# Performance work log

Hardware: AMD Instinct MI355X
Metric: run time of the kernel (lower is better)

Reference implementation:

```python
import math
import jax
import jax.numpy as jnp
from jax import lax

D_MODEL = 1024
BATCH = 8
SEQ = 4096
DEPTH = 4

GRID_W = 64
EPS = 1e-6

S5_WIDTH = D_MODEL // 2
S5_GROUP = 16
S5_GROUPS = S5_WIDTH // S5_GROUP
S5_STATE = 64
S5_MAX_RE = -1e-4

HEAD_DIM = 64
N_Q_HEADS = (D_MODEL // 2) // HEAD_DIM
N_KV_HEADS = 2
Q_PER_KV = N_Q_HEADS // N_KV_HEADS
ATTN_WIDTH = N_Q_HEADS * HEAD_DIM
KV_WIDTH = N_KV_HEADS * HEAD_DIM
ROPE_AXIS_DIM = HEAD_DIM // 2
ROPE_FREQS = ROPE_AXIS_DIM // 2
ROPE_BASE = 10000.0
Q_BLOCK = 128

HYB_IN = S5_WIDTH + ATTN_WIDTH + 2 * KV_WIDTH
HYB_OUT = S5_WIDTH + ATTN_WIDTH

LRU_WIDTH = D_MODEL
LRU_HEADS = 16
LRU_BLOCK = LRU_WIDTH // LRU_HEADS
CONV_WIDTH = 4
CONV_LEFT = 2
LRU_C = 8.0

D_FF = 4 * D_MODEL

N_EVEN = (DEPTH + 1) // 2
N_ODD = DEPTH // 2


def rms_norm(x, w):
    xf = x.astype(jnp.float32)
    y = xf * lax.rsqrt(jnp.mean(xf * xf, axis=-1, keepdims=True) + EPS)
    return (y * w.astype(jnp.float32)).astype(x.dtype)


def _linear_combine(e1, e2):
    a1, b1 = e1
    a2, b2 = e2
    return a1 * a2, a2 * b1 + b2


def _complex_linear_combine(e1, e2):
    ar1, ai1, br1, bi1 = e1
    ar2, ai2, br2, bi2 = e2
    return (ar1 * ar2 - ai1 * ai2,
            ar1 * ai2 + ai1 * ar2,
            ar2 * br1 - ai2 * bi1 + br2,
            ar2 * bi1 + ai2 * br1 + bi2)


def s5_mixer(u, lam_re, lam_im, log_dt, b_re, b_im, c_re, c_im, d, glu_w, glu_b):
    bsz, seq, _ = u.shape
    f32 = jnp.float32
    uf = u.astype(f32).reshape(bsz, seq, S5_GROUPS, S5_GROUP)
    y = uf * d.astype(f32).reshape(S5_GROUPS, S5_GROUP)
    for direction in range(2):
        lr = jnp.minimum(lam_re[direction].astype(f32), S5_MAX_RE)
        li = lam_im[direction].astype(f32)
        dt = jnp.exp(log_dt[direction].astype(f32))[:, None]
        mag = jnp.exp(lr * dt)
        abar_re = mag * jnp.cos(li * dt)
        abar_im = mag * jnp.sin(li * dt)
        den = lr * lr + li * li
        nr = abar_re - 1.0
        f_re = (nr * lr + abar_im * li) / den
        f_im = (abar_im * lr - nr * li) / den
        br = b_re[direction].astype(f32)
        bi = b_im[direction].astype(f32)
        bb_re = f_re[..., None] * br - f_im[..., None] * bi
        bb_im = f_re[..., None] * bi + f_im[..., None] * br
        bu_re = jnp.einsum("bsgc,gpc->bsgp", uf, bb_re)
        bu_im = jnp.einsum("bsgc,gpc->bsgp", uf, bb_im)
        a_shape = (1, seq, S5_GROUPS, S5_STATE)
        _, _, h_re, h_im = lax.associative_scan(
            _complex_linear_combine,
            (jnp.broadcast_to(abar_re, a_shape), jnp.broadcast_to(abar_im, a_shape), bu_re, bu_im),
            reverse=(direction == 1), axis=1)
        y = y + (jnp.einsum("bsgp,gcp->bsgc", h_re, c_re[direction].astype(f32))
                 - jnp.einsum("bsgp,gcp->bsgc", h_im, c_im[direction].astype(f32)))
    y = y.reshape(bsz, seq, S5_WIDTH)
    g = jax.nn.gelu(y)
    out = g * jax.nn.sigmoid(g @ glu_w.astype(f32) + glu_b.astype(f32))
    return out.astype(u.dtype)


def axial_rope_tables(seq):
    rows = seq // GRID_W
    row_idx = jnp.repeat(jnp.arange(rows, dtype=jnp.float32), GRID_W)
    col_idx = jnp.tile(jnp.arange(GRID_W, dtype=jnp.float32), rows)
    inv_freq = ROPE_BASE ** (-jnp.arange(ROPE_FREQS, dtype=jnp.float32) / ROPE_FREQS)
    ang = jnp.stack([row_idx[:, None] * inv_freq, col_idx[:, None] * inv_freq], axis=1)
    return jnp.cos(ang), jnp.sin(ang)


def apply_axial_rope(x, cos, sin):
    shp = x.shape
    xs = x.reshape(shp[0], shp[1], shp[2], 2, 2, ROPE_FREQS)
    x1, x2 = xs[..., 0, :], xs[..., 1, :]
    c = cos[None, :, None]
    s = sin[None, :, None]
    return jnp.stack([x1 * c - x2 * s, x2 * c + x1 * s], axis=-2).reshape(shp)


def axial_gqa(q, k, v, q_norm, k_norm, cos, sin):
    bsz, seq, _ = q.shape
    f32 = jnp.float32
    qf = rms_norm(q.astype(f32).reshape(bsz, seq, N_Q_HEADS, HEAD_DIM), q_norm)
    kf = rms_norm(k.astype(f32).reshape(bsz, seq, N_KV_HEADS, HEAD_DIM), k_norm)
    qf = apply_axial_rope(qf, cos, sin) * (HEAD_DIM ** -0.5)
    kf = apply_axial_rope(kf, cos, sin)
    vf = v.astype(f32).reshape(bsz, seq, N_KV_HEADS, HEAD_DIM)
    n_blk = seq // Q_BLOCK
    qb = qf.reshape(bsz, n_blk, Q_BLOCK, N_KV_HEADS, Q_PER_KV, HEAD_DIM).transpose(1, 0, 2, 3, 4, 5)

    def block(q_blk):
        s = jnp.einsum("bqkgd,bskd->bkgqs", q_blk, kf)
        p = jax.nn.softmax(s, axis=-1)
        return jnp.einsum("bkgqs,bskd->bqkgd", p, vf)

    o = lax.map(block, qb)
    o = o.transpose(1, 0, 2, 3, 4, 5).reshape(bsz, seq, ATTN_WIDTH)
    return o.astype(q.dtype)


def rglru_mixer(z, conv_w, conv_b, ra_w, ra_b, ix_w, ix_b, lam):
    bsz, seq, _ = z.shape
    f32 = jnp.float32
    zf = z.astype(f32)
    gate, xr = zf[..., :LRU_WIDTH], zf[..., LRU_WIDTH:]
    xc = lax.conv_general_dilated(
        xr, conv_w.astype(f32)[:, None, :], window_strides=(1,),
        padding=[(CONV_LEFT, CONV_WIDTH - 1 - CONV_LEFT)],
        dimension_numbers=("NWC", "WIO", "NWC"),
        feature_group_count=LRU_WIDTH) + conv_b.astype(f32)
    xb = xc.reshape(bsz, seq, LRU_HEADS, LRU_BLOCK)
    hs = []
    for direction in range(2):
        r = jax.nn.sigmoid(jnp.einsum("bshi,hij->bshj", xb, ra_w[direction].astype(f32)).reshape(bsz, seq, LRU_WIDTH)
                           + ra_b[direction].astype(f32))
        i = jax.nn.sigmoid(jnp.einsum("bshi,hij->bshj", xb, ix_w[direction].astype(f32)).reshape(bsz, seq, LRU_WIDTH)
                           + ix_b[direction].astype(f32))
        log_a = -LRU_C * r * jax.nn.softplus(-lam[direction].astype(f32))
        a = jnp.exp(log_a)
        b = jnp.sqrt(-jnp.expm1(2.0 * log_a)) * (i * xc)
        _, h = lax.associative_scan(_linear_combine, (a, b), reverse=(direction == 1), axis=1)
        hs.append(h)
    y = hs[0] + hs[1]
    return (y * jax.nn.gelu(gate)).astype(z.dtype)


def setup_inputs(seed: int = 0) -> dict:
    key = jax.random.key(seed)
    keys = iter(jax.random.split(key, 48))

    def normal(shape, std):
        return std * jax.random.normal(next(keys), shape, jnp.float32)

    def uniform(shape, lo, hi):
        return jax.random.uniform(next(keys), shape, jnp.float32, lo, hi)

    D = D_MODEL
    x = normal((BATCH, SEQ, D), 1.0)
    c = normal((BATCH, D), 1.0)
    norm_w = 1.0 + normal((DEPTH, 2, D), 0.02)
    ada_w = normal((DEPTH, D, 6 * D), 0.1 * D ** -0.5)
    gate_offset = jnp.tile(jnp.repeat(jnp.array([0.0, 0.0, 1.0], jnp.float32), D), 2)
    ada_b = normal((DEPTH, 6 * D), 0.02) + gate_offset
    mlp_w1 = normal((DEPTH, D, D_FF), D ** -0.5)
    mlp_w2 = normal((DEPTH, D_FF, D), D_FF ** -0.5)
    final_norm_w = 1.0 + normal((D,), 0.02)

    hyb_w_in = normal((N_EVEN, D, HYB_IN), D ** -0.5)
    s5_lam_re = -0.5 + normal((N_EVEN, 2, S5_GROUPS, S5_STATE), 0.01)
    s5_lam_im = jnp.pi * jnp.arange(S5_STATE, dtype=jnp.float32) + normal((N_EVEN, 2, S5_GROUPS, S5_STATE), 0.01)
    s5_log_dt = uniform((N_EVEN, 2, S5_GROUPS), math.log(1e-3), math.log(1e-1))
    s5_b_re = normal((N_EVEN, 2, S5_GROUPS, S5_STATE, S5_GROUP), (2 * S5_GROUP) ** -0.5)
    s5_b_im = normal((N_EVEN, 2, S5_GROUPS, S5_STATE, S5_GROUP), (2 * S5_GROUP) ** -0.5)
    s5_c_re = normal((N_EVEN, 2, S5_GROUPS, S5_GROUP, S5_STATE), S5_STATE ** -0.5)
    s5_c_im = normal((N_EVEN, 2, S5_GROUPS, S5_GROUP, S5_STATE), S5_STATE ** -0.5)
    s5_d = normal((N_EVEN, S5_WIDTH), 1.0)
    s5_glu_w = normal((N_EVEN, S5_WIDTH, S5_WIDTH), S5_WIDTH ** -0.5)
    s5_glu_b = normal((N_EVEN, S5_WIDTH), 0.01)
    attn_q_norm = 1.0 + normal((N_EVEN, HEAD_DIM), 0.02)
    attn_k_norm = 1.0 + normal((N_EVEN, HEAD_DIM), 0.02)
    hyb_w_out = normal((N_EVEN, HYB_OUT, D), HYB_OUT ** -0.5)

    rec_w_in = normal((N_ODD, D, 2 * LRU_WIDTH), D ** -0.5)
    rec_conv_w = normal((N_ODD, CONV_WIDTH, LRU_WIDTH), CONV_WIDTH ** -0.5)
    rec_conv_b = normal((N_ODD, LRU_WIDTH), 0.01)
    rec_ra_w = normal((N_ODD, 2, LRU_HEADS, LRU_BLOCK, LRU_BLOCK), LRU_BLOCK ** -0.5)
    rec_ra_b = normal((N_ODD, 2, LRU_WIDTH), 0.01)
    rec_ix_w = normal((N_ODD, 2, LRU_HEADS, LRU_BLOCK, LRU_BLOCK), LRU_BLOCK ** -0.5)
    rec_ix_b = normal((N_ODD, 2, LRU_WIDTH), 0.01)
    a_c = uniform((N_ODD, 2, LRU_WIDTH), 0.9, 0.999)
    s = a_c ** (1.0 / LRU_C)
    rec_lam = jnp.log(s) - jnp.log1p(-s)
    rec_w_out = normal((N_ODD, LRU_WIDTH, D), LRU_WIDTH ** -0.5)

    return {"x": x, "c": c, "norm_w": norm_w, "ada_w": ada_w, "ada_b": ada_b,
            "mlp_w1": mlp_w1, "mlp_w2": mlp_w2, "final_norm_w": final_norm_w,
            "hyb_w_in": hyb_w_in, "s5_lam_re": s5_lam_re, "s5_lam_im": s5_lam_im,
            "s5_log_dt": s5_log_dt, "s5_b_re": s5_b_re, "s5_b_im": s5_b_im,
            "s5_c_re": s5_c_re, "s5_c_im": s5_c_im, "s5_d": s5_d,
            "s5_glu_w": s5_glu_w, "s5_glu_b": s5_glu_b,
            "attn_q_norm": attn_q_norm, "attn_k_norm": attn_k_norm, "hyb_w_out": hyb_w_out,
            "rec_w_in": rec_w_in, "rec_conv_w": rec_conv_w, "rec_conv_b": rec_conv_b,
            "rec_ra_w": rec_ra_w, "rec_ra_b": rec_ra_b, "rec_ix_w": rec_ix_w,
            "rec_ix_b": rec_ix_b, "rec_lam": rec_lam, "rec_w_out": rec_w_out}


def reference(x, c, norm_w, ada_w, ada_b, mlp_w1, mlp_w2, final_norm_w,
              hyb_w_in, s5_lam_re, s5_lam_im, s5_log_dt, s5_b_re, s5_b_im,
              s5_c_re, s5_c_im, s5_d, s5_glu_w, s5_glu_b,
              attn_q_norm, attn_k_norm, hyb_w_out,
              rec_w_in, rec_conv_w, rec_conv_b, rec_ra_w, rec_ra_b, rec_ix_w,
              rec_ix_b, rec_lam, rec_w_out):
    seq = x.shape[1]
    cos, sin = axial_rope_tables(seq)
    c_act = jax.nn.silu(c)
    h = x
    for layer in range(DEPTH):
        mod = (c_act @ ada_w[layer] + ada_b[layer])[:, None, :]
        sh1, sc1, g1, sh2, sc2, g2 = jnp.split(mod, 6, axis=-1)
        u = rms_norm(h, norm_w[layer, 0]) * (1.0 + sc1) + sh1
        if layer % 2 == 0:
            e = layer // 2
            z = u @ hyb_w_in[e]
            z_s5 = z[..., :S5_WIDTH]
            z_q = z[..., S5_WIDTH:S5_WIDTH + ATTN_WIDTH]
            z_k = z[..., S5_WIDTH + ATTN_WIDTH:S5_WIDTH + ATTN_WIDTH + KV_WIDTH]
            z_v = z[..., S5_WIDTH + ATTN_WIDTH + KV_WIDTH:]
            y_s5 = s5_mixer(z_s5, s5_lam_re[e], s5_lam_im[e], s5_log_dt[e], s5_b_re[e], s5_b_im[e],
                            s5_c_re[e], s5_c_im[e], s5_d[e], s5_glu_w[e], s5_glu_b[e])
            y_att = axial_gqa(z_q, z_k, z_v, attn_q_norm[e], attn_k_norm[e], cos, sin)
            mix = jnp.concatenate([y_s5, y_att], axis=-1) @ hyb_w_out[e]
        else:
# ... rest of the reference not shown
```

## Files before the change

kernel.hip:

```cpp
#include <hip/hip_runtime.h>
#include <hip/hip_bf16.h>
#include <hip/hip_cooperative_groups.h>
#include <cstdio>
#include <cstdint>
#include <cmath>
namespace cg = cooperative_groups;
__device__ __forceinline__ int otid() { int t = threadIdx.x; asm volatile("" : "+v"(t)); return t; }
__device__ __forceinline__ float shx(float v, int mask, int lane) { return __builtin_bit_cast(float, __builtin_amdgcn_ds_bpermute((lane ^ mask) << 2, __builtin_bit_cast(int, v))); }
namespace pg8 {
#define PG8_LAS __attribute__((address_space(3)))
typedef unsigned short bf16_t;
typedef short bf16x8 __attribute__((ext_vector_type(8)));
typedef float f32x4 __attribute__((ext_vector_type(4)));
typedef unsigned u32x4 __attribute__((ext_vector_type(4)));
constexpr int BM = 256, BK = 64, HALF = 128, HTB = HALF * BK * 2  , STAGE_BYTES = 8 * HTB, NXCD = 8, WGM = 8;

__host__ __device__ __forceinline__ int lds_byte(int r, int c) { const int st = (r >> 4) * 2 + (c >> 5), rr = r & 15, cc = c & 31, ob = rr * 64 + cc * 2; return st * 1024 + (ob ^ (((ob >> 9) & 1) << 5)); }
__host__ __device__ __forceinline__ void stage_rc(int b, int& R, int& C) { const int st = b / 1024, sb = b % 1024, swz = sb ^ (((sb >> 9) & 1) << 5); R = (st >> 1) * 16 + swz / 64; C = (st & 1) * 32 + (swz % 64) / 2; }
__host__ __device__ __forceinline__ int perm32(int rho) { const int n = rho >> 4, i = rho & 15; return 8 * (i >> 2) + 4 * n + (i & 3); }

struct Unit { int pm, pn; };
typedef unsigned u32x2 __attribute__((ext_vector_type(2)));
}
namespace pg8 {
// ... 549 lines not shown
    const double x = r * 0.0625, x2 = x * x;
    double sn = x * (1.0 + x2 * (-1.0 / 6.0 + x2 * (1.0 / 120.0 + x2 * (-1.0 / 5040.0 + x2 * (1.0 / 362880.0 + x2 * (-1.0 / 39916800.0 + x2 * (1.0 / 6227020800.0)))))));
    double cs = 1.0 + x2 * (-0.5 + x2 * (1.0 / 24.0 + x2 * (-1.0 / 720.0 + x2 * (1.0 / 40320.0 + x2 * (-1.0 / 3628800.0 + x2 * (1.0 / 479001600.0))))));
#pragma unroll
    for (int i = 0; i < 4; ++i) { const double c2 = cs * cs - sn * sn, s2 = 2.0 * cs * sn; cs = c2; sn = s2; }
    c = cs; s = sn;
}
__device__ __forceinline__ double dexp_small(double x) {
    const double y = x * (1.0 / 64.0);
    double e = 1.0 + y * (1.0 + y * (0.5 + y * (1.0 / 6.0 + y * (1.0 / 24.0 + y * (1.0 / 120.0 + y * (1.0 / 720.0 + y * (1.0 / 5040.0 + y * (1.0 / 40320.0))))))));
#pragma unroll
    for (int i = 0; i < 6; ++i) e = e * e;
    return e;
}

__device__ __forceinline__ void p0_transpose_item(const float* W, int K, int N, bf16_t* WT, LAS float* scr, int item, int lane) {
    const int nblk = N / 32, kb = item / nblk, nb = item % nblk, k0 = 64 * kb, n0 = 32 * nb;
#pragma unroll 8
    for (int i = 0; i < 32; ++i) { const int kk = 2 * i + (lane >> 5); scr[kk * 33 + (lane & 31)] = W[(size_t)(k0 + kk) * N + n0 + (lane & 31)]; }
    asm volatile("s_waitcnt lgkmcnt(0)" ::: "memory");
    const int c = lane & 7;
#pragma unroll
    for (int j = 0; j < 4; ++j) { const int n = (lane >> 3) + 8 * j; const LAS float* s = scr + (8 * c) * 33 + n;
        v4u o; o.x = pk2(s[0 * 33], s[1 * 33]); o.y = pk2(s[2 * 33], s[3 * 33]); o.z = pk2(s[4 * 33], s[5 * 33]); o.w = pk2(s[6 * 33], s[7 * 33]);
        *(v4u*)(WT + (size_t)(n0 + n) * K + k0 + 8 * c) = o; }
    asm volatile("s_waitcnt lgkmcnt(0)" ::: "memory");
}
__device__ __forceinline__ void skinny_gemm(const LAS float* Al, LAS float* red, const float* W, int ldw, int col0, float* out, int ldo, const float* bias, int tid) {
    const int wave = tid >> 6, lane = tid & 63;
    float acc[8];
#pragma unroll
    for (int b = 0; b < 8; ++b) acc[b] = 0.f;
    const float* wp = W + (size_t)(128 * wave) * ldw + col0 + lane;
#pragma unroll 8
    for (int k = 0; k < 128; ++k) {
        const float w = wp[(size_t)k * ldw];
#pragma unroll
        for (int b = 0; b < 8; ++b) acc[b] += Al[b * 1024 + 128 * wave + k] * w;
    }
#pragma unroll
    for (int b = 0; b < 8; ++b) red[(wave * 8 + b) * 64 + lane] = acc[b];
    __syncthreads();
    { const int b = tid >> 6; float s = 0.f;
#pragma unroll
      for (int w = 0; w < 8; ++w) s += red[(w * 8 + b) * 64 + lane];
      out[(size_t)b * ldo + col0 + lane] = s + (bias ? bias[col0 + lane] : 0.f); }
    __syncthreads();
}

__device__ __forceinline__ void s5_tables(int e, int g, const float* lam_re, const float* lam_im, const float* log_dt, const float* b_re, const float* b_im, const float* c_re, const float* c_im,
                                          bf16_t* TT, bf16_t* PT, f32x2* A32, LAS unsigned char* lds, int tid) {
    LAS f32x2* PW = (LAS f32x2*)lds;
    LAS f32x2* BB = PW + 2 * 64 * 33;
    LAS f32x2* CC = BB + 2 * 64 * 16;
    LAS float* KF = (LAS float*)(CC + 2 * 16 * 64);
    if (tid < 128) {
        const int d = tid >> 6, p = tid & 63;
        const int li_ = ((e * 2 + d) * 32 + g) * 64 + p;
        const double lr = (double)fminf(lam_re[li_], -1e-4f), li = (double)lam_im[li_];
        const double dt = dexp_small((double)log_dt[(e * 2 + d) * 32 + g] * 0.25); const double dt4 = (dt * dt) * (dt * dt);
        double ar1 = 1.0, ai1 = 0.0;
        for (int tau = 0; tau <= 32; ++tau) {
            const double mag = dexp_small((double)tau * lr * dt4);
            double c, s; dcis((double)tau * li * dt4, c, s);
            PW[(d * 64 + p) * 33 + tau] = mk2((float)(mag * c), (float)(mag * s));
            if (tau == 1) { ar1 = mag * c; ai1 = mag * s; }
            if (tau == 32) A32[(g * 2 + d) * 64 + p] = mk2((float)(mag * c), (float)(mag * s));
        }
        const double den = lr * lr + li * li, nr = ar1 - 1.0;
        const double fre = (nr * lr + ai1 * li) / den, fim = (ai1 * lr - nr * li) / den;
        for (int c = 0; c < 16; ++c) { const double br = (double)b_re[(size_t)li_ * 16 + c], bi = (double)b_im[(size_t)li_ * 16 + c];
            BB[(d * 64 + p) * 16 + c] = mk2((float)(fre * br - fim * bi), (float)(fre * bi + fim * br)); }
    }
#pragma unroll
    for (int i = 0; i < 4; ++i) { const int idx = tid + 512 * i; const int d = idx >> 10, r = idx & 1023;
        const size_t src = (size_t)((e * 2 + d) * 32 + g) * 1024 + r; CC[idx] = mk2(c_re[src], c_im[src]); }
    __syncthreads();
    {   const int d = tid >> 8, c = (tid >> 4) & 15, cp = tid & 15;
        float kacc[32];
#pragma unroll
        for (int t = 0; t < 32; ++t) kacc[t] = 0.f;
        for (int p = 0; p < 64; ++p) {
            const f32x2 cc = CC[(d * 16 + c) * 64 + p], bb = BB[(d * 64 + p) * 16 + cp];
            const float cbr = cc.x * bb.x - cc.y * bb.y, cbi = cc.x * bb.y + cc.y * bb.x;
#pragma unroll
            for (int t = 0; t < 32; ++t) { const f32x2 pw = PW[(d * 64 + p) * 33 + t]; kacc[t] += cbr * pw.x - cbi * pw.y; }
        }
#pragma unroll
        for (int t = 0; t < 32; ++t) KF[(d * 32 + t) * 256 + c * 16 + cp] = kacc[t];
    }
    __syncthreads();
    for (int i = 0; i < 64; ++i) {
        const int idx = tid + 512 * i, n = idx >> 6, ch = idx & 63, sl = ch >> 1, cp0 = (ch & 1) * 8, tl = n >> 4, c = n & 15;
        float v[8];
#pragma unroll
        for (int j = 0; j < 8; ++j) { float x = 0.f; if (tl >= sl) x += KF[(tl - sl) * 256 + c * 16 + cp0 + j]; if (sl >= tl) x += KF[(32 + sl - tl) * 256 + c * 16 + cp0 + j]; v[j] = x; }
        v4u o; o.x = pk2(v[0], v[1]); o.y = pk2(v[2], v[3]); o.z = pk2(v[4], v[5]); o.w = pk2(v[6], v[7]);
        *(v4u*)(TT + ((size_t)(g * 512 + n) * 768 + sl * 16 + cp0)) = o;
    }
    for (int i = 0; i < 32; ++i) {
        const int idx = tid + 512 * i, n = idx >> 5, ch = idx & 31, col0 = ch * 8, q = col0 >> 6, p0 = col0 & 63, d = q >> 1, tl = n >> 4, c = n & 15;
        const int tau = d == 0 ? tl + 1 : 32 - tl;
        float v[8];
#pragma unroll
        for (int j = 0; j < 8; ++j) { const f32x2 cc = CC[(d * 16 + c) * 64 + p0 + j], pw = PW[(d * 64 + p0 + j) * 33 + tau];
            const float wr_ = cc.x * pw.x - cc.y * pw.y, wi_ = cc.x * pw.y + cc.y * pw.x; v[j] = (q & 1) ? -wi_ : wr_; }
        v4u o; o.x = pk2(v[0], v[1]); o.y = pk2(v[2], v[3]); o.z = pk2(v[4], v[5]); o.w = pk2(v[6], v[7]);
        *(v4u*)(TT + ((size_t)(g * 512 + n) * 768 + 512 + col0)) = o;
    }
    for (int i = 0; i < 32; ++i) {
        const int idx = tid + 512 * i, n = idx >> 6, ch = idx & 63, sl = ch >> 1, cp0 = (ch & 1) * 8, d = n >> 7, ri = (n >> 6) & 1, p = n & 63;
        const int tau = d == 0 ? 31 - sl : sl;
        const f32x2 pw = PW[(d * 64 + p) * 33 + tau];
        float v[8];
#pragma unroll
        for (int j = 0; j < 8; ++j) { const f32x2 bb = BB[(d * 64 + p) * 16 + cp0 + j]; v[j] = ri ? (pw.x * bb.y + pw.y * bb.x) : (pw.x * bb.x - pw.y * bb.y); }
        v4u o; o.x = pk2(v[0], v[1]); o.y = pk2(v[2], v[3]); o.z = pk2(v[4], v[5]); o.w = pk2(v[6], v[7]);
        *(v4u*)(PT + ((size_t)(g * 256 + n) * 512 + sl * 16 + cp0)) = o;
    }
    __syncthreads();
}

__device__ __forceinline__ void rope_table(f32x2* gtab, int tid) {
    for (int idx = tid; idx < 1024; idx += NTHR) { const int pos = idx >> 4, f = idx & 15;
        const float invf = __builtin_amdgcn_exp2f(-(float)f * (13.287712379549449f / 16.0f));
        double c, s; dcis((double)((float)pos * invf), c, s); gtab[idx] = mk2((float)c, (float)s); }
}
__device__ __forceinline__ void qkprep_phase(bf16_t* Q, bf16_t* Kb, const float* qn, const float* kn, const f32x2* gtab, LAS unsigned char* lds, int tid, int gw, int ngw) {
    LAS f32x2* tab = (LAS f32x2*)lds;
    for (int idx = tid; idx < 1024; idx += NTHR) tab[idx] = gtab[idx];
    __syncthreads();
    const int lane = tid & 63, j = lane & 7;
    const int axis = j >> 2, fb = (j & 1) * 8; const bool second = (j & 2) != 0;
    const float C2 = 0.125f * 1.4426950408889634f;
    for (int it = gw; it < MTOK + MTOK / 4; it += ngw) {
        bf16_t* ptr; const float* nwp; int tok; float scale;
        if (it < MTOK) { tok = it; ptr = Q + (size_t)tok * 512 + lane * 8; nwp = qn; scale = C2; }
        else { tok = (it - MTOK) * 4 + (lane >> 4); ptr = Kb + (size_t)tok * 128 + (lane & 15) * 8; nwp = kn; scale = 1.0f; }
        const int s = tok & 4095, pos = axis == 0 ? (s >> 6) : (s & 63);
        const v4u raw = *(const v4u*)ptr;
        float x[8] = {bflo(raw.x), bfhi(raw.x), bflo(raw.y), bfhi(raw.y), bflo(raw.z), bfhi(raw.z), bflo(raw.w), bfhi(raw.w)};
        float ss = 0.f;
#pragma unroll
        for (int i = 0; i < 8; ++i) ss += x[i] * x[i];
        ss += shx(ss, 1, lane); ss += shx(ss, 2, lane); ss += shx(ss, 4, lane);
        const float rs = 1.0f / sqrtf(ss * (1.0f / 64.0f) + 1e-6f);
        const f32x4 w0 = *(const f32x4*)(nwp + j * 8), w1 = *(const f32x4*)(nwp + j * 8 + 4);
        float y[8], o[8];
#pragma unroll
        for (int i = 0; i < 8; ++i) y[i] = x[i] * rs * (i < 4 ? w0[i] : w1[i - 4]);
#pragma unroll
        for (int i = 0; i < 8; ++i) { const float pr = shx(y[i], 2, lane); const f32x2 cs = tab[pos * 16 + fb + i];
            o[i] = (second ? (y[i] * cs.x + pr * cs.y) : (y[i] * cs.x - pr * cs.y)) * scale; }
        v4u w; w.x = cvt_pk_bf16(o[0], o[1]); w.y = cvt_pk_bf16(o[2], o[3]); w.z = cvt_pk_bf16(o[4], o[5]); w.w = cvt_pk_bf16(o[6], o[7]);
        *(v4u*)ptr = w;
    }
}

__device__ __forceinline__ void s5_scan_phase(const float* E, bf16_t* AP, const f32x2* A32, int tid, int bid, int G) {
    for (int it = bid; it < 256; it += G) {
        const int g = it & 31, b = it >> 5;
        if (tid < 128) {
            const int d = tid >> 6, p = tid & 63;
            const f32x2 a = A32[(g * 2 + d) * 64 + p];
            const float* Eb = E + (size_t)(g * 1024 + b * 128) * 256 + d * 128 + p;
            bf16_t* Hb = AP + (size_t)(g * 1024 + b * 128) * 768 + 512 + d * 128 + p;
            float hr = 0.f, hi = 0.f;
            for (int kk = 0; kk < 128; kk += 8) {
                float er[8], ei[8];
#pragma unroll
                for (int j = 0; j < 8; ++j) { const int k = d ? 127 - (kk + j) : kk + j; er[j] = Eb[(size_t)k * 256]; ei[j] = Eb[(size_t)k * 256 + 64]; }
#pragma unroll
                for (int j = 0; j < 8; ++j) { const int k = d ? 127 - (kk + j) : kk + j;
                    Hb[(size_t)k * 768] = (bf16_t)f2bf(hr); Hb[(size_t)k * 768 + 64] = (bf16_t)f2bf(hi);
                    const float nr = a.x * hr - a.y * hi + er[j], ni = a.x * hi + a.y * hr + ei[j]; hr = nr; hi = ni; }
            }
        }
    }
}

__device__ __forceinline__ float frcp(float x) { return __builtin_amdgcn_rcpf(x); }
__device__ __forceinline__ float fsig(float x) { return frcp(1.0f + __builtin_amdgcn_exp2f(-1.4426950408889634f * x)); }
__device__ __forceinline__ float fgelu(float x) { const float z = 0.7978845608028654f * (x + 0.044715f * x * x * x); return x * frcp(1.0f + __builtin_amdgcn_exp2f(-2.8853900817779268f * z)); }
__device__ __forceinline__ void rglru_phase(int o, const bf16_t* Z, bf16_t* HF, bf16_t* MIX, const float* conv_w, const float* conv_b, const float* ra_w, const float* ra_b,
                                            const float* ix_w, const float* ix_b, const float* lam, LAS unsigned char* lds, int tid, int bid, int G) {
    LAS bf16_t* XA = (LAS bf16_t*)lds;
    LAS float* SA = (LAS float*)(lds + 36864);
    LAS float* SB = SA + 256 * 33;
    LAS float* SEGA = SB + 256 * 33;
    LAS float* SEGB = SEGA + 512;
    LAS float* CAR = SEGB + 512;
    LAS bf16_t* RAW = (LAS bf16_t*)(lds + 36864 + 67584 + 4096 + 256);
    const int wave = tid >> 6, lane = tid & 63, n32 = lane & 31, hi = lane >> 5;
    for (int unit = bid; unit < 256; unit += G) {
        const int b = unit >> 5, hd = (unit & 31) >> 1, hf = unit & 1;
        const int ic0 = 64 * hd, oc0 = ic0 + 32 * hf, cg = tid & 7;
        float cw[4][8], cb[8];
#pragma unroll
        for (int i = 0; i < 8; ++i) { cb[i] = conv_b[o * 1024 + ic0 + 8 * cg + i];
#pragma unroll
            for (int j = 0; j < 4; ++j) cw[j][i] = conv_w[(o * 4 + j) * 1024 + ic0 + 8 * cg + i]; }
        const bf16_t* Zx = Z + (size_t)b * SEQ * 2048 + 1024 + ic0;
#pragma unroll 1
        for (int dir = 0; dir < 2; ++dir) {
            bf16x8 BR[4], BI[4];
#pragma unroll
            for (int ks = 0; ks < 4; ++ks)
#pragma unroll
                for (int i = 0; i < 8; ++i) { const int k = 16 * ks + 8 * hi + i; const size_t off = ((size_t)((o * 2 + dir) * 16 + hd) * 64 + k) * 64 + 32 * hf + n32;
                    BR[ks][i] = (short)f2bf(ra_w[off]); BI[ks][i] = (short)f2bf(ix_w[off]); }
            const int och = oc0 + n32;
            const float rab = ra_b[(o * 2 + dir) * 1024 + och], ixb = ix_b[(o * 2 + dir) * 1024 + och];
            const float lm = lam[(o * 2 + dir) * 1024 + och];
            const float sp8 = 8.0f * 1.4426950408889634f * (fmaxf(-lm, 0.f) + log1pf(__expf(-fabsf(lm))));
            if (tid < 32) CAR[tid] = 0.f;
            v4u pre[5];
            {   const int t0 = dir ? 256 * 15 : 0;
#pragma unroll
                for (int k = 0; k < 5; ++k) { const int idx = tid + 512 * k, r = idx >> 3, p8 = idx & 7, ts = t0 - 2 + r;
                    pre[k] = (v4u){0u, 0u, 0u, 0u};
                    if (idx < 2072 && ts >= 0 && ts < SEQ) pre[k] = *(const v4u*)(Zx + (size_t)ts * 2048 + 8 * p8); }
            }
#pragma unroll 1
            for (int ci = 0; ci < 16; ++ci) {
                const int c = dir ? 15 - ci : ci, t0 = 256 * c;
                const int tid = otid(), wave = tid >> 6, lane = tid & 63, n32 = lane & 31, hi = lane >> 5, cg = tid & 7;
#pragma unroll
                for (int k = 0; k < 5; ++k) { const int idx = tid + 512 * k, r = idx >> 3, p8 = idx & 7; if (idx < 2072) *(LAS v4u*)(RAW + r * 72 + 8 * p8) = pre[k]; }
                __syncthreads();
                if (ci < 15) { const int tn = dir ? t0 - 256 : t0 + 256;
#pragma unroll
                    for (int k = 0; k < 5; ++k) { const int idx = tid + 512 * k, r = idx >> 3, p8 = idx & 7, ts = tn - 2 + r;
                        pre[k] = (v4u){0u, 0u, 0u, 0u};
                        if (idx < 2072 && ts >= 0 && ts < SEQ) pre[k] = *(const v4u*)(Zx + (size_t)ts * 2048 + 8 * p8); } }
                v4u gtv[2], hfv[2];
                if (dir) {
#pragma unroll
                    for (int i2 = 0; i2 < 2; ++i2) { const int idx = tid + 512 * i2, tt = idx >> 2, c8 = (idx & 3) * 8; const size_t m = (size_t)b * SEQ + t0 + tt;
                        gtv[i2] = *(const v4u*)(Z + m * 2048 + oc0 + c8); hfv[i2] = *(const v4u*)(HF + m * 1024 + oc0 + c8); } }
#pragma unroll 2
                for (int i4 = 0; i4 < 4; ++i4) {
                    const int tt = (tid >> 3) + 64 * i4;
                    float xc[8];
#pragma unroll
                    for (int i = 0; i < 8; ++i) xc[i] = cb[i];
#pragma unroll
                    for (int j = 0; j < 4; ++j) { const v4u raw = *(const LAS v4u*)(RAW + (tt + j) * 72 + 8 * cg);
                        xc[0] += cw[j][0] * bflo(raw.x); xc[1] += cw[j][1] * bfhi(raw.x); xc[2] += cw[j][2] * bflo(raw.y); xc[3] += cw[j][3] * bfhi(raw.y);
                        xc[4] += cw[j][4] * bflo(raw.z); xc[5] += cw[j][5] * bfhi(raw.z); xc[6] += cw[j][6] * bflo(raw.w); xc[7] += cw[j][7] * bfhi(raw.w); }
                    v4u w; w.x = cvt_pk_bf16(xc[0], xc[1]); w.y = cvt_pk_bf16(xc[2], xc[3]); w.z = cvt_pk_bf16(xc[4], xc[5]); w.w = cvt_pk_bf16(xc[6], xc[7]);
                    *(LAS v4u*)(XA + tt * 72 + 8 * cg) = w;
                    if ((cg >> 2) == hf) {
#pragma unroll
                        for (int i = 0; i < 8; ++i) SB[tt * 33 + (8 * cg - 32 * hf) + i] = xc[i]; }
                }
                __syncthreads();
                f32x16 accR = {}, accI = {};
#pragma unroll
                for (int ks = 0; ks < 4; ++ks) { const bf16x8 a = *(const LAS bf16x8*)(XA + (32 * wave + n32) * 72 + 16 * ks + 8 * hi);
                    accR = __builtin_amdgcn_mfma_f32_32x32x16_bf16(a, BR[ks], accR, 0, 0, 0); accI = __builtin_amdgcn_mfma_f32_32x32x16_bf16(a, BI[ks], accI, 0, 0, 0); }
#pragma unroll
                for (int r = 0; r < 16; ++r) { const int tt = 32 * wave + (r & 3) + 8 * (r >> 2) + 4 * hi;
                    const float rr = fsig(accR[r] + rab), ii = fsig(accI[r] + ixb);
                    const float av = __builtin_amdgcn_exp2f(-sp8 * rr); const float bm = __builtin_amdgcn_sqrtf(fmaxf((1.0f - av) * (1.0f + av), 0.f));
                    const float xcv = SB[tt * 33 + n32];
                    SA[tt * 33 + n32] = av; SB[tt * 33 + n32] = bm * ii * xcv; }
                __syncthreads();
                {   const int seg = tid >> 5, n = tid & 31;
                    float av[16], bv[16];
#pragma unroll
                    for (int i = 0; i < 16; ++i) { const int q = 16 * seg + i, tt = dir ? 255 - q : q; av[i] = SA[tt * 33 + n]; bv[i] = SB[tt * 33 + n]; }
                    float A = 1.f, Bv = 0.f;
#pragma unroll
                    for (int i = 0; i < 16; ++i) { Bv = av[i] * Bv + bv[i]; A *= av[i]; }
                    SEGA[seg * 32 + n] = A; SEGB[seg * 32 + n] = Bv;
                    __syncthreads();
                    float h = CAR[(ci & 1) * 32 + n];
                    for (int s = 0; s < seg; ++s) h = SEGA[s * 32 + n] * h + SEGB[s * 32 + n];
#pragma unroll
                    for (int i = 0; i < 16; ++i) { const int q = 16 * seg + i, tt = dir ? 255 - q : q; h = av[i] * h + bv[i]; SB[tt * 33 + n] = h; }
                    if (seg == 15) CAR[((ci + 1) & 1) * 32 + n] = h;
                }
                __syncthreads();
#pragma unroll
                for (int i2 = 0; i2 < 2; ++i2) { const int idx = tid + 512 * i2, tt = idx >> 2, c8 = (idx & 3) * 8; const size_t m = (size_t)b * SEQ + t0 + tt;
                    float hv[8];
#pragma unroll
                    for (int i = 0; i < 8; ++i) hv[i] = SB[tt * 33 + c8 + i];
                    if (dir == 0) { v4u w; w.x = cvt_pk_bf16(hv[0], hv[1]); w.y = cvt_pk_bf16(hv[2], hv[3]); w.z = cvt_pk_bf16(hv[4], hv[5]); w.w = cvt_pk_bf16(hv[6], hv[7]);
                        *(v4u*)(HF + m * 1024 + oc0 + c8) = w; }
                    else { const v4u f = hfv[i2], gt = gtv[i2];
                        const float y0 = (hv[0] + bflo(f.x)) * fgelu(bflo(gt.x)), y1 = (hv[1] + bfhi(f.x)) * fgelu(bfhi(gt.x));
                        const float y2 = (hv[2] + bflo(f.y)) * fgelu(bflo(gt.y)), y3 = (hv[3] + bfhi(f.y)) * fgelu(bfhi(gt.y));
                        const float y4 = (hv[4] + bflo(f.z)) * fgelu(bflo(gt.z)), y5 = (hv[5] + bfhi(f.z)) * fgelu(bfhi(gt.z));
                        const float y6 = (hv[6] + bflo(f.w)) * fgelu(bflo(gt.w)), y7 = (hv[7] + bfhi(f.w)) * fgelu(bfhi(gt.w));
                        v4u w; w.x = cvt_pk_bf16(y0, y1); w.y = cvt_pk_bf16(y2, y3); w.z = cvt_pk_bf16(y4, y5); w.w = cvt_pk_bf16(y6, y7);
                        *(v4u*)(MIX + m * 1024 + oc0 + c8) = w; }
                }
            }
            __syncthreads();
        }
    }
}
struct Args { const float* in[31]; float* out; unsigned char* ws; int ph_lo, ph_hi; };
enum { K_P0 = 0, K_P0B, K_INPROJ, K_S5E, K_ATTN, K_S5Y, K_GLU, K_RGLRU, K_OUTPROJ, K_MLP1, K_MLP2, K_FINAL };
constexpr int NPHASE = 29;
#ifndef DUP_PH
#define DUP_PH (-1)
#define NDUP 0
#endif
constexpr int PTAB_OFF = 146432, DESC_OFF = 146432 + 512;
typedef unsigned long long u64;
__device__ __forceinline__ u64 ldptr(const LAS u64* t, int i) { const u64 v = t[i]; const unsigned lo = __builtin_amdgcn_readfirstlane((unsigned)v), hi = __builtin_amdgcn_readfirstlane((unsigned)(v >> 32)); return ((u64)hi << 32) | lo; }
#define INP(i) ((const float*)ldptr(PTAB, (i)))
#define WSP(T, off) ((T*)(ws + (off)))

__global__ void __launch_bounds__(NTHR) fwd_mega(Args args) {
    extern __shared__ __attribute__((aligned(16))) unsigned char lds_raw[];
    LAS unsigned char* lds0 = (LAS unsigned char*)lds_raw;
    cg::grid_group grid = cg::this_grid();
    if (threadIdx.x == 0) { LAS u64* PT0 = (LAS u64*)(lds0 + PTAB_OFF);
#pragma unroll
        for (int i = 0; i < 31; ++i) PT0[i] = (u64)args.in[i];
        PT0[31] = (u64)args.out; PT0[32] = (u64)args.ws;
    }
    __syncthreads();
    const int ph_lo = args.ph_lo, ph_hi = args.ph_hi;

    if (ph_lo == 0) {
        const int tid = otid(), lane = tid & 63, wave = __builtin_amdgcn_readfirstlane(tid >> 6);
        const int G = gridDim.x, bid = blockIdx.x;
        const int vcu = (G % 8 == 0) ? (bid % 8) * (G / 8) + bid / 8 : bid;
        const int gw = vcu * NWAVES + wave, NGW = G * NWAVES;
        LAS unsigned char* lds = lds0; LAS u64* PTAB = (LAS u64*)(lds + PTAB_OFF);
        unsigned char* ws = (unsigned char*)ldptr(PTAB, 32);
        if (bid == 0) rope_table(WSP(f32x2, WS_ROPE), tid);

            for (int it = G - 1 - bid; it < 64; it += G) { const int ee = it >> 5, g = it & 31;
                s5_tables(ee, g, INP(9), INP(10), INP(11), INP(12), INP(13), INP(14), INP(15), WSP(bf16_t, WS_TT) + (size_t)ee * TT_LAYER, WSP(bf16_t, WS_PT) + (size_t)ee * PT_LAYER, WSP(f32x2, WS_A32) + ee * 4096, lds, tid); }
            {   LAS float* Al = (LAS float*)lds; LAS float* red = Al + 8192;
                bool loaded = false;
                for (int it = bid; it < 4 * 96; it += G) {
                    if (!loaded) { const float* cvec = INP(1); for (int i = tid; i < 8192; i += NTHR) { const float v = cvec[i]; Al[i] = v / (1.0f + __expf(-v)); } __syncthreads(); loaded = true; }
                    const int ll = it / 96, cbk = it % 96;
                    skinny_gemm(Al, red, INP(3) + (size_t)ll * 1024 * 6144, 6144, cbk * 64, WSP(float, WS_MOD) + (size_t)ll * 8 * 6144, 6144, INP(4) + (size_t)ll * 6144, tid);
                }
                __syncthreads();
            }
            {   LAS float* scr = (LAS float*)(lds + wave * 16384);
#pragma unroll 1
                for (int mi = 0; mi < 18; ++mi) {
                    const float* W; bf16_t* WT; int K, N;
                    if (mi < 2)       { W = INP(8) + (size_t)mi * 1024 * 1280; WT = WSP(bf16_t, WS_WHIN) + (size_t)mi * 1280 * 1024; K = 1024; N = 1280; }
                    else if (mi < 4)  { W = INP(21) + (size_t)(mi - 2) * 1024 * 1024; WT = WSP(bf16_t, WS_WHOUT) + (size_t)(mi - 2) * 1024 * 1024; K = 1024; N = 1024; }
                    else if (mi < 6)  { W = INP(17) + (size_t)(mi - 4) * 512 * 512; WT = WSP(bf16_t, WS_WGLU) + (size_t)(mi - 4) * 512 * 512; K = 512; N = 512; }
                    else if (mi < 8)  { W = INP(22) + (size_t)(mi - 6) * 1024 * 2048; WT = WSP(bf16_t, WS_WRIN) + (size_t)(mi - 6) * 2048 * 1024; K = 1024; N = 2048; }
                    else if (mi < 10) { W = INP(30) + (size_t)(mi - 8) * 1024 * 1024; WT = WSP(bf16_t, WS_WROUT) + (size_t)(mi - 8) * 1024 * 1024; K = 1024; N = 1024; }
                    else if (mi < 14) { W = INP(5) + (size_t)(mi - 10) * 1024 * 4096; WT = WSP(bf16_t, WS_W1) + (size_t)(mi - 10) * 4096 * 1024; K = 1024; N = 4096; }
                    else              { W = INP(6) + (size_t)(mi - 14) * 4096 * 1024; WT = WSP(bf16_t, WS_W2) + (size_t)(mi - 14) * 1024 * 4096; K = 4096; N = 1024; }
                    const int nit = (K / 64) * (N / 32);
                    for (int it = gw; it < nit; it += NGW) p0_transpose_item(W, K, N, WT, scr, it, lane);
                }
            }
    }
#pragma unroll 1
    for (int step = (ph_lo > 1 ? ph_lo : 1); step < ph_hi + NDUP; ++step) {
        if (step > ph_lo) grid.sync();
        const int ph = (DUP_PH < 0 || step <= DUP_PH) ? step : (step <= DUP_PH + NDUP ? DUP_PH : step - NDUP);
        const int tid = otid(), lane = tid & 63, wave = __builtin_amdgcn_readfirstlane(tid >> 6);
        unsigned lb_ = 0; asm volatile("" : "+s"(lb_));
        LAS unsigned char* lds = lds0 + lb_; LAS u64* PTAB = (LAS u64*)(lds + PTAB_OFF); LAS u64* DESC = (LAS u64*)(lds + DESC_OFF);
        int G = gridDim.x, bid = blockIdx.x;
        asm volatile("" : "+s"(G), "+s"(bid));
        const int vcu = (G % 8 == 0) ? (bid % 8) * (G / 8) + bid / 8 : bid;
        const int gw = vcu * NWAVES + wave, NGW = G * NWAVES;
        u64 wsv_ = ldptr(PTAB, 32), outv_ = ldptr(PTAB, 31);
        asm volatile("" : "+s"(wsv_), "+s"(outv_));
        unsigned char* ws = (unsigned char*)wsv_;
        float* out = (float*)outv_;
        int kind, l = 0;
        if (ph == 0) kind = K_P0; else if (ph == 1) kind = K_P0B; else if (ph == NPHASE - 1) kind = K_FINAL;
        else { int q = ph - 2, sub; if (q < 8) { l = 0; sub = q; } else if (q < 13) { l = 1; sub = q - 8; } else if (q < 21) { l = 2; sub = q - 13; } else { l = 3; sub = q - 21; }
            if ((l & 1) == 0) kind = (sub == 0) ? K_INPROJ : (sub == 1) ? K_S5E : (sub == 2) ? K_ATTN : (sub == 3) ? K_S5Y : (sub == 4) ? K_GLU : (sub == 5) ? K_OUTPROJ : (sub == 6) ? K_MLP1 : K_MLP2;
            else kind = (sub == 0) ? K_INPROJ : (sub == 1) ? K_RGLRU : (sub == 2) ? K_OUTPROJ : (sub == 3) ? K_MLP1 : K_MLP2; }
        const int e = l >> 1;
        const bool even = (l & 1) == 0;

        if (kind == K_P0B) {
            {   LAS float* Al = (LAS float*)lds; LAS float* red = Al + 8192;
                for (int it = bid; it < 360; it += G) {
                    int r = it, ll = 0, n1b = 20;
                    for (ll = 0; ll < 4; ++ll) { n1b = (ll & 1) ? 32 : 20; if (r < n1b + 64) break; r -= n1b + 64; }
                    const bool first = r < n1b; const int cbk = first ? r : r - n1b;
                    const float* shp = WSP(float, WS_MOD) + (size_t)ll * 8 * 6144 + (first ? 0 : 3072);
                    __syncthreads();
                    for (int i = tid; i < 8192; i += NTHR) Al[i] = shp[(size_t)(i >> 10) * 6144 + (i & 1023)];
                    __syncthreads();
                    const float* W; int ldw; float* o; int ldo;
                    if (first) { if (ll & 1) { W = INP(22) + (size_t)(ll >> 1) * 1024 * 2048; ldw = 2048; } else { W = INP(8) + (size_t)(ll >> 1) * 1024 * 1280; ldw = 1280; } o = WSP(float, WS_SHW1) + (size_t)ll * 8 * 2048; ldo = 2048; }
                    else { W = INP(5) + (size_t)ll * 1024 * 4096; ldw = 4096; o = WSP(float, WS_SHW2) + (size_t)ll * 8 * 4096; ldo = 4096; }
                    skinny_gemm(Al, red, W, ldw, cbk * 64, o, ldo, nullptr, tid);
                }
            }
            {   const float* x = INP(0); const float* norm_w = INP(2); const float* MOD = WSP(float, WS_MOD); bf16_t* HW = WSP(bf16_t, WS_HW); float* ROWSS = WSP(float, WS_ROWSS);
                for (int m = gw; m < MTOK; m += NGW) {
                    const int b = m >> 12;
                    const f32x4* xr = (const f32x4*)(x + (size_t)m * DM) + lane;
                    float ss = 0.f;
#pragma unroll
                    for (int j = 0; j < 4; ++j) { const f32x4 v = xr[64 * j]; ss += (v[0] * v[0] + v[1] * v[1]) + (v[2] * v[2] + v[3] * v[3]);
                        const int col = 4 * lane + 256 * j;
                        const f32x4 nw = *(const f32x4*)(norm_w + col), sc = *(const f32x4*)(MOD + (size_t)b * 6144 + 1024 + col);
                        const f32x4 hw = v * nw * (sc + 1.0f);
                        v2u w; w.x = cvt_pk_bf16(hw[0], hw[1]); w.y = cvt_pk_bf16(hw[2], hw[3]); *(v2u*)(HW + (size_t)m * DM + col) = w; }
                    ss = wave_sum(ss, lane);
                    if (lane < 16) ROWSS[(size_t)m * 16 + lane] = lane == 0 ? ss : 0.f;
                }
            }
        } else if (kind == K_FINAL) {
            const float* final_w = INP(7); const float* ROWSS = WSP(float, WS_ROWSS);
            for (int m = gw; m < MTOK; m += NGW) {
                const float v = lane < 16 ? ROWSS[(size_t)m * 16 + lane] : 0.f;
                const float ss = wave_sum(v, lane);
                const float rstd = 1.0f / sqrtf(ss * (1.0f / 1024.0f) + 1e-6f);
                f32x4* orow = (f32x4*)(out + (size_t)m * DM) + lane;
#pragma unroll
                for (int j = 0; j < 4; ++j) { const f32x4 fw = *(const f32x4*)(final_w + 4 * lane + 256 * j); orow[64 * j] = orow[64 * j] * rstd * fw; }
            }
        } else if (kind == K_RGLRU) {
            rglru_phase(e, WSP(bf16_t, R_Z), WSP(bf16_t, R_HF), WSP(bf16_t, R_MIX), INP(23), INP(24), INP(25), INP(26), INP(27), INP(28), INP(29), lds, tid, bid, G);
        } else if (kind == K_ATTN) {
            s5_scan_phase(WSP(float, R_E), WSP(bf16_t, R_AP), WSP(f32x2, WS_A32) + e * 4096, tid, bid, G);
            const attn_body::AttnTensors AT{(const attn_body::bf16*)WSP(bf16_t, R_Q), (const attn_body::bf16*)WSP(bf16_t, R_K), (const attn_body::bf16*)WSP(bf16_t, R_V), (attn_body::bf16*)(WSP(bf16_t, R_MIX) + 512)};
            const attn_body::StaticOrder SO(G, bid);
            attn_body::attn_phase<attn_body::StaticOrder>((char*)lds_raw + lb_, AT, SO);
        } else {
            pg8::Gemm g{}; pg8::Sched S{}; pg8::Epi E{};
            S.G = G; S.c = bid; S.mode = 0; S.nM = 128; E.d = DESC;
            const float* mod_l = WSP(float, WS_MOD) + (size_t)l * 8 * 6144;
            u64 dv[15];
#pragma unroll
            for (int i = 0; i < 15; ++i) dv[i] = 0;
            if (kind == K_INPROJ) {
                g.A = WSP(bf16_t, WS_HW); g.lda = 1024; g.K = 1024; g.perm = 1; g.ldb = 1024;
                dv[0] = (u64)WSP(float, WS_ROWSS); dv[1] = (u64)(WSP(float, WS_SHW1) + (size_t)l * 8 * 2048); dv[14] = 2048;
                if (even) { g.Bt = WSP(bf16_t, WS_WHIN) + (size_t)e * 1280 * 1024; S.nN = 5; E.mode = pg8::EM_INA; dv[2] = (u64)WSP(bf16_t, R_AP); dv[3] = (u64)WSP(bf16_t, R_Q); dv[4] = (u64)WSP(bf16_t, R_K); dv[5] = (u64)WSP(bf16_t, R_V); }
                else { g.Bt = WSP(bf16_t, WS_WRIN) + (size_t)e * 2048 * 1024; S.nN = 8; E.mode = pg8::EM_INB; dv[2] = (u64)WSP(bf16_t, R_Z); }
            } else if (kind == K_S5E) {
                g.A = WSP(bf16_t, R_AP); g.lda = 768; g.K = 512; g.perm = 0; g.Bt = WSP(bf16_t, WS_PT) + (size_t)e * PT_LAYER; g.ldb = 512;
                S.mode = 1; S.nN = 1; E.mode = pg8::EM_S5E; dv[6] = (u64)WSP(float, R_E);
            } else if (kind == K_S5Y) {
                g.A = WSP(bf16_t, R_AP); g.lda = 768; g.K = 768; g.perm = 1; g.Bt = WSP(bf16_t, WS_TT) + (size_t)e * TT_LAYER; g.ldb = 768;
                S.mode = 2; S.nN = 2; E.mode = pg8::EM_S5Y; dv[2] = (u64)WSP(bf16_t, R_G); dv[13] = (u64)WSP(bf16_t, R_AP); dv[12] = (u64)(INP(16) + e * 512);
            } else if (kind == K_GLU) {
                g.A = WSP(bf16_t, R_G); g.lda = 512; g.K = 512; g.perm = 1; g.Bt = WSP(bf16_t, WS_WGLU) + (size_t)e * 512 * 512; g.ldb = 512;
                S.nN = 2; E.mode = pg8::EM_GLU; dv[2] = (u64)WSP(bf16_t, R_MIX); dv[13] = (u64)WSP(bf16_t, R_G); dv[12] = (u64)(INP(18) + e * 512);
            } else if (kind == K_OUTPROJ) {
                g.A = WSP(bf16_t, R_MIX); g.lda = 1024; g.K = 1024; g.perm = 0; g.Bt = (even ? WSP(bf16_t, WS_WHOUT) : WSP(bf16_t, WS_WROUT)) + (size_t)e * 1024 * 1024; g.ldb = 1024;
                S.nN = 4; E.mode = pg8::EM_RES; dv[6] = (u64)out; dv[7] = (l == 0) ? (u64)INP(0) : (u64)out; dv[8] = (u64)(mod_l + 2048);
                dv[9] = (u64)(INP(2) + (size_t)(l * 2 + 1) * 1024); dv[10] = (u64)(mod_l + 4096); dv[2] = (u64)WSP(bf16_t, WS_HW); dv[11] = (u64)WSP(float, WS_ROWSS);
            } else if (kind == K_MLP1) {
                g.A = WSP(bf16_t, WS_HW); g.lda = 1024; g.K = 1024; g.perm = 1; g.Bt = WSP(bf16_t, WS_W1) + (size_t)l * 4096 * 1024; g.ldb = 1024;
                S.nN = 16; E.mode = pg8::EM_MLP1; dv[0] = (u64)WSP(float, WS_ROWSS); dv[1] = (u64)(WSP(float, WS_SHW2) + (size_t)l * 8 * 4096); dv[14] = 4096; dv[2] = (u64)WSP(bf16_t, R_HID);
            } else {
                g.A = WSP(bf16_t, R_HID); g.lda = 4096; g.K = 4096; g.perm = 0; g.Bt = WSP(bf16_t, WS_W2) + (size_t)l * 1024 * 4096; g.ldb = 4096;
                S.nN = 4; E.mode = pg8::EM_RES; dv[6] = (u64)out; dv[7] = (u64)out; dv[8] = (u64)(mod_l + 5120);
                if (l < 3) { dv[9] = (u64)(INP(2) + (size_t)((l + 1) * 2) * 1024); dv[10] = (u64)(WSP(float, WS_MOD) + (size_t)(l + 1) * 8 * 6144 + 1024); }
                dv[2] = (u64)WSP(bf16_t, WS_HW); dv[11] = (u64)WSP(float, WS_ROWSS);
            }
            __syncthreads();
            if (tid == 0) {
#pragma unroll
                for (int i = 0; i < 15; ++i) DESC[i] = dv[i];
            }
            __syncthreads();
            S.nwg = (S.mode == 1) ? 128 : (S.mode == 2 ? 256 : S.nM * S.nN);
            pg8::gemm_phase<pg8::Epi, pg8::Sched, true, true>(lds, g, S, E);
            if (kind == K_S5E) { __syncthreads(); qkprep_phase(WSP(bf16_t, R_Q), WSP(bf16_t, R_K), INP(19) + e * 64, INP(20) + e * 64, WSP(f32x2, WS_ROPE), lds, tid, gw, NGW); }
        }
    }
}

extern "C" void kernel_launch(void* const* d_in, const int* in_sizes, int n_in, void* d_out, int out_size, void* d_ws, size_t ws_size, hipStream_t stream) {
    static int grid = 0;
    if (grid == 0) {
        int dev = 0, cus = 0, per_cu = 0;
        (void)hipGetDevice(&dev); (void)hipDeviceGetAttribute(&cus, hipDeviceAttributeMultiprocessorCount, dev);
        (void)hipFuncSetAttribute((const void*)fwd_mega, hipFuncAttributeMaxDynamicSharedMemorySize, LDS_BYTES);
        (void)hipOccupancyMaxActiveBlocksPerMultiprocessor(&per_cu, (const void*)fwd_mega, NTHR, LDS_BYTES);
        if (per_cu < 1) per_cu = 1;
        (void)hipGetLastError();
        grid = cus * per_cu;
        if (ws_size < WS_END) fprintf(stderr, "kernel_launch: workspace too small: %zu < %zu\n", ws_size, (size_t)WS_END);
        if (n_in != 31) fprintf(stderr, "kernel_launch: expected 31 inputs, got %d\n", n_in);
    }
    Args a{};
    for (int i = 0; i < 31; ++i) a.in[i] = (const float*)d_in[i];
    a.out = (float*)d_out; a.ws = (unsigned char*)d_ws; a.ph_lo = 0; a.ph_hi = NPHASE;
    void* kargs[] = {&a};
    hipError_t err = hipLaunchCooperativeKernel((const void*)fwd_mega, dim3(grid), dim3(NTHR), kargs, LDS_BYTES, stream);
    if (err != hipSuccess) fprintf(stderr, "cooperative launch failed: %s (grid %d)\n", hipGetErrorString(err), grid);
}
```

Measured before the change: 5.792 ms.

## Replace cooperative grid.sync with hierarchical per-XCD atomic barrier

Adds a two-level barrier: blocks first arrive on a counter for their own XCD, then one leader per XCD arrives on a top-level counter, and each XCD's blocks are released by a per-XCD generation flag. This is meant to cut the cross-die contention and latency of cooperative-groups grid.sync between the many phases. Per-XCD block counts are found at runtime from the hardware XCC id. The barrier state lives at the start of the workspace, which is zeroed by a memset on every launch. It adds a spin timeout fallback, an extra memset, and risks correctness if the first workspace bytes overlap other data.

```diff
diff --git a/kernel.hip b/kernel.hip
--- a/kernel.hip
+++ b/kernel.hip
@@ -875,6 +875,74 @@
         }
     }
 }
+#define RLX_AGENT __ATOMIC_RELAXED, __HIP_MEMORY_SCOPE_AGENT
+#define XB_TMO      128
+#define XB_XCNT(j)  (256  + 64 * (j))
+#define XB_XSUB(j)  (1280 + 64 * (j))
+#define XB_XGEN(j)  (2304 + 64 * (j))
+#define XB_TOP      3328
+#define XB_TOPGEN   3392
+#define XCD_BAR_WORDS 3456
+#define XB_SPIN_CAP (1u << 18)
+
+__device__ __forceinline__ unsigned xb_ld(unsigned* p)              { return __hip_atomic_load(p, __ATOMIC_RELAXED, __HIP_MEMORY_SCOPE_AGENT); }
+__device__ __forceinline__ unsigned xb_add(unsigned* p, unsigned v) { return __hip_atomic_fetch_add(p, v, __ATOMIC_RELAXED, __HIP_MEMORY_SCOPE_AGENT); }
+__device__ __forceinline__ unsigned xb_xcc_id() { return (unsigned)__builtin_amdgcn_s_getreg((3 << 11) | 20) & 0xFu; }
+#define XB_SPIN(cond, bar) do { unsigned _sp = 0; while (cond) { __builtin_amdgcn_s_sleep(1); \
+    if ((++_sp & 255u) == 0u) { if (xb_ld(&(bar)[XB_TMO])) break; if (_sp > XB_SPIN_CAP) { atomicAdd(&(bar)[XB_TMO], 1u); break; } } } } while (0)
+
+struct XcdBarrier {
+    unsigned* bar; unsigned x;
+    volatile LAS unsigned* st;
+};
+
+__device__ __forceinline__ XcdBarrier xcd_barrier_post(unsigned* bar, volatile LAS unsigned* st) {
+    XcdBarrier b; b.bar = bar; b.x = xb_xcc_id(); b.st = st;
+    if (threadIdx.x == 0) (void)xb_add(&bar[XB_XCNT(b.x)], 1u);
+    return b;
+}
+__device__ __forceinline__ void xcd_barrier_complete(unsigned* bar, unsigned x, unsigned& nloc, unsigned& nx) {
+    const unsigned G = gridDim.x * gridDim.y * gridDim.z;
+    unsigned sum, cnt, mine, sp = 0u;
+    for (;;) {
+        sum = 0u; cnt = 0u; mine = 0u;
+#pragma unroll
+        for (unsigned j = 0; j < 16; ++j) { const unsigned c = xb_ld(&bar[XB_XCNT(j)]); sum += c; cnt += (c > 0u) ? 1u : 0u; mine = (j == x) ? c : mine; }
+        if (sum == G) break;
+        __builtin_amdgcn_s_sleep(1);
+        if ((++sp & 255u) == 0u) { if (xb_ld(&bar[XB_TMO])) break; if (sp > XB_SPIN_CAP) { atomicAdd(&bar[XB_TMO], 1u); break; } }
+    }
+    nloc = mine > 0u ? mine : 1u; nx = cnt > 0u ? cnt : 1u;
+}
+
+__device__ __forceinline__ void xcd_barrier(const XcdBarrier& b) {
+    asm volatile("s_waitcnt vmcnt(0)" ::: "memory");
+    __syncthreads();
+    if (threadIdx.x == 0) {
+        unsigned* bar = b.bar;
+        __builtin_amdgcn_s_waitcnt(0);
+        unsigned nloc = b.st[0], nx = b.st[1];
+        if (nloc == 0u) { xcd_barrier_complete(bar, b.x, nloc, nx); b.st[0] = nloc; b.st[1] = nx; }
+        const unsigned old = xb_add(&bar[XB_XSUB(b.x)], 1u);
+        const unsigned gen = old / nloc;
+        if (old + 1u == (gen + 1u) * nloc) {
+            __builtin_amdgcn_fence(__ATOMIC_RELEASE, "agent");
+            asm volatile("s_waitcnt vmcnt(0)" ::: "memory");
+            const unsigned og = xb_add(&bar[XB_TOP], 1u);
+            const unsigned tg = og / nx;
+            if (og + 1u == (tg + 1u) * nx) xb_add(&bar[XB_TOPGEN], 1u);
+            else XB_SPIN(xb_ld(&bar[XB_TOPGEN]) == tg, bar);
+            __builtin_amdgcn_fence(__ATOMIC_ACQUIRE, "agent");
+            xb_add(&bar[XB_XGEN(b.x)], 1u);
+            asm volatile("s_waitcnt vmcnt(0)" ::: "memory");
+        } else {
+            XB_SPIN(xb_ld(&bar[XB_XGEN(b.x)]) == gen, bar);
+            __builtin_amdgcn_fence(__ATOMIC_ACQUIRE, "agent");
+            asm volatile("s_waitcnt vmcnt(0)" ::: "memory");
+        }
+    }
+    __syncthreads();
+}
 struct Args { const float* in[31]; float* out; unsigned char* ws; int ph_lo, ph_hi; };
 enum { K_P0 = 0, K_P0B, K_INPROJ, K_S5E, K_ATTN, K_S5Y, K_GLU, K_RGLRU, K_OUTPROJ, K_MLP1, K_MLP2, K_FINAL };
 constexpr int NPHASE = 29;
@@ -882,7 +950,7 @@
 #define DUP_PH (-1)
 #define NDUP 0
 #endif
-constexpr int PTAB_OFF = 146432, DESC_OFF = 146432 + 512;
+constexpr int PTAB_OFF = 146432, DESC_OFF = 146432 + 512, MISC_OFF = 146432 + 768;
 typedef unsigned long long u64;
 __device__ __forceinline__ u64 ldptr(const LAS u64* t, int i) { const u64 v = t[i]; const unsigned lo = __builtin_amdgcn_readfirstlane((unsigned)v), hi = __builtin_amdgcn_readfirstlane((unsigned)(v >> 32)); return ((u64)hi << 32) | lo; }
 #define INP(i) ((const float*)ldptr(PTAB, (i)))
@@ -897,8 +965,10 @@
         for (int i = 0; i < 31; ++i) PT0[i] = (u64)args.in[i];
         PT0[31] = (u64)args.out; PT0[32] = (u64)args.ws;
     }
+    if (threadIdx.x < 2) ((LAS unsigned*)(lds0 + MISC_OFF))[threadIdx.x] = 0u;
     __syncthreads();
     const int ph_lo = args.ph_lo, ph_hi = args.ph_hi;
+    const XcdBarrier xbar = xcd_barrier_post((unsigned*)args.ws, (volatile LAS unsigned*)(lds0 + MISC_OFF));
 
     if (ph_lo == 0) {
         const int tid = otid(), lane = tid & 63, wave = __builtin_amdgcn_readfirstlane(tid >> 6);
@@ -938,7 +1008,7 @@
     }
 #pragma unroll 1
     for (int step = (ph_lo > 1 ? ph_lo : 1); step < ph_hi + NDUP; ++step) {
-        if (step > ph_lo) grid.sync();
+        if (step > ph_lo) { if (step == 1) grid.sync(); else xcd_barrier(xbar); }
         const int ph = (DUP_PH < 0 || step <= DUP_PH) ? step : (step <= DUP_PH + NDUP ? DUP_PH : step - NDUP);
         const int tid = otid(), lane = tid & 63, wave = __builtin_amdgcn_readfirstlane(tid >> 6);
         unsigned lb_ = 0; asm volatile("" : "+s"(lb_));
@@ -1067,6 +1137,7 @@
         if (ws_size < WS_END) fprintf(stderr, "kernel_launch: workspace too small: %zu < %zu\n", ws_size, (size_t)WS_END);
         if (n_in != 31) fprintf(stderr, "kernel_launch: expected 31 inputs, got %d\n", n_in);
     }
+    (void)hipMemsetAsync(d_ws, 0, 16384, stream);
     Args a{};
     for (int i = 0; i < 31; ++i) a.in[i] = (const float*)d_in[i];
     a.out = (float*)d_out; a.ws = (unsigned char*)d_ws; a.ph_lo = 0; a.ph_hi = NPHASE;
```

New measurement: 5.324 ms. 1.09x faster.
